# Kernel optimization log

Measured on AMD Instinct MI355X. Metric: run time of the kernel, lower is better.

The kernel has to match this reference:

```python
import math
import jax
import jax.numpy as jnp
from jax import lax

D_MODEL = 1024
BATCH = 8
SEQ = 2048
DEPTH = 2
DEC_BATCH = 128
DEC_SEQ = 4
PAST_LEN = 16384

HEAD_DIM = 64
N_MIXERS = 4
HEADS = D_MODEL // (N_MIXERS * HEAD_DIM)
RET_DK = HEAD_DIM
RET_DV = HEAD_DIM
GLA_DK = HEAD_DIM // 2
GLA_DV = HEAD_DIM
GLA_GATE_RANK = 16
GLA_GATE_NORM = 16.0
HG_DK = HEAD_DIM
HG_DV = HEAD_DIM
GDN_DK = HEAD_DIM
GDN_DV = HEAD_DIM
CONV_W = 4
GDN_CONV_CH = HEADS * (2 * GDN_DK + GDN_DV)
MIX_WIDTH = HEADS * (RET_DV + GLA_DV + HG_DV + GDN_DV)
D_FF = ((8 * D_MODEL // 3 + 127) // 128) * 128
CHUNK = 64
ROPE_BASE = 10000.0
LN_EPS = 1e-5
RMS_EPS = 1e-6
ALPHA = (2.0 * DEPTH) ** 0.25
DEEPNORM_BETA = (8.0 * DEPTH) ** -0.25
N_MOD = 9
MIX_COLS = (
    HEADS * RET_DK, HEADS * RET_DK, HEADS * RET_DV, HEADS * RET_DV,
    HEADS * GLA_DK, HEADS * GLA_DK, HEADS * GLA_DV, GLA_GATE_RANK, HEADS * GLA_DV,
    HEADS * HG_DK, HEADS * HG_DK, HEADS * HG_DV, HEADS * HG_DV,
    GDN_CONV_CH, HEADS, HEADS, HEADS * GDN_DV,
)
IN_COLS = sum(MIX_COLS)


def _layer_norm(x, g, b):
    xf = x.astype(jnp.float32)
    mu = jnp.mean(xf, axis=-1, keepdims=True)
    var = jnp.mean(jnp.square(xf - mu), axis=-1, keepdims=True)
    y = (xf - mu) * lax.rsqrt(var + LN_EPS)
    return (y * g.astype(jnp.float32) + b.astype(jnp.float32)).astype(x.dtype)


def _rms(x, g=None):
    xf = x.astype(jnp.float32)
    y = xf * lax.rsqrt(jnp.mean(jnp.square(xf), axis=-1, keepdims=True) + RMS_EPS)
    return y if g is None else y * g.astype(jnp.float32)


def _l2norm(x):
    xf = x.astype(jnp.float32)
    return xf * lax.rsqrt(jnp.sum(jnp.square(xf), axis=-1, keepdims=True) + RMS_EPS)


def _rotary(x, pos):
    half = x.shape[-1] // 2
    inv = ROPE_BASE ** (-jnp.arange(half, dtype=jnp.float32) / half)
    ang = pos[:, None] * inv[None, :]
    cos = jnp.cos(ang)[None, :, None, :]
    sin = jnp.sin(ang)[None, :, None, :]
    x1, x2 = x[..., :half], x[..., half:]
    return jnp.concatenate([x1 * cos - x2 * sin, x1 * sin + x2 * cos], axis=-1)


def _swiglu(h, wi, wo):
    a, b = jnp.split(h @ wi, 2, axis=-1)
    return (jax.nn.silu(a) * b) @ wo


def _split_cols(t):
    out, start = [], 0
    for w in MIX_COLS:
        out.append(t[..., start:start + w])
        start += w
    return out


def _chunking(T):
    c = min(CHUNK, T)
    return c, -(-T // c) * c


def _prep(t, tp, c):
    t = jnp.swapaxes(t, 1, 2).astype(jnp.float32)
    b, h, T, d = t.shape
    t = jnp.pad(t, ((0, 0), (0, 0), (0, tp - T), (0, 0)))
    return jnp.moveaxis(t.reshape(b, h, tp // c, c, d), 2, 0)


def _unchunk(o, T):
    nc, b, h, c, d = o.shape
    o = jnp.moveaxis(o, 0, 2).reshape(b, h, nc * c, d)[:, :, :T]
    return jnp.swapaxes(o, 1, 2)


def _gla_scan(q, k, v, g, s0):
    T = q.shape[1]
    c, tp = _chunking(T)
    xs = tuple(_prep(t, tp, c) for t in (q, k, v, g))
    causal = jnp.tril(jnp.ones((c, c), dtype=bool))[:, :, None]

    def step(S, inp):
        qc, kc, vc, gc = inp
        G = jnp.cumsum(gc, axis=2)
        diff = G[:, :, :, None, :] - G[:, :, None, :, :]
        decay = jnp.where(causal, jnp.exp(jnp.where(causal, diff, 0.0)), 0.0)
        att = jnp.einsum('bhtd,bhsd,bhtsd->bhts', qc, kc, decay)
        o = att @ vc + (qc * jnp.exp(G)) @ S
        gl = G[:, :, -1:, :]
        S = jnp.exp(gl[:, :, 0, :, None]) * S + jnp.einsum('bhsd,bhsv->bhdv', kc * jnp.exp(gl - G), vc)
        return S, o

    s, o = lax.scan(step, s0.astype(jnp.float32), xs)
    return _unchunk(o, T), s.astype(s0.dtype)


def _gdn_scan(q, k, v, beta, g, s0):
    T = q.shape[1]
    c, tp = _chunking(T)
    xs = tuple(_prep(t, tp, c) for t in (q, k, v, beta[..., None], g[..., None]))
    incl = jnp.tril(jnp.ones((c, c), dtype=bool))
    strict = jnp.tril(jnp.ones((c, c), dtype=bool), -1)
    eye = jnp.eye(c, dtype=jnp.float32)

    def step(S, inp):
        qc, kc, vc, bc, gc = inp
        G = jnp.cumsum(gc, axis=2)
        diff = G - jnp.swapaxes(G, -1, -2)
        L = jnp.where(incl, jnp.exp(jnp.where(incl, diff, 0.0)), 0.0)
        a = jnp.where(strict, bc * (kc @ jnp.swapaxes(kc, -1, -2)) * L, 0.0)
        tm = eye + a
        u = lax.linalg.triangular_solve(tm, bc * vc, left_side=True, lower=True, unit_diagonal=True)
        w = lax.linalg.triangular_solve(tm, bc * jnp.exp(G) * kc, left_side=True, lower=True, unit_diagonal=True)
        delta = u - w @ S
        o = ((qc @ jnp.swapaxes(kc, -1, -2)) * L) @ delta + (qc * jnp.exp(G)) @ S
        gl = G[:, :, -1:, :]
        S = jnp.exp(gl) * S + jnp.swapaxes(kc * jnp.exp(gl - G), -1, -2) @ delta
        return S, o

    s, o = lax.scan(step, s0.astype(jnp.float32), xs)
    return _unchunk(o, T), s.astype(s0.dtype)


def _causal_conv(u, buf, w):
    T = u.shape[1]
    up = jnp.concatenate([buf.astype(u.dtype), u], axis=1)
    out = sum(up[:, i:i + T] * w[i] for i in range(CONV_W))
    return out, up[:, -(CONV_W - 1):].astype(buf.dtype)


def _token_mixing(h, pos, lb_l, st, l, p):
    B, T, _ = h.shape
    f32 = jnp.float32
    ret_s, gla_s, hg_s, gdn_s, conv_s = st
    (rq, rk, rv, rg, aq, ak, av, alr, ag, hq, hf, hi, hg, dqkv, db, da, dg) = _split_cols(h @ p['w_in'][l])
    heads = lambda t: t.reshape(B, T, HEADS, -1)

    q = _rotary(heads(rq).astype(f32), pos)
    k = _rotary(heads(rk).astype(f32), pos) * RET_DK ** -0.5
    ret_decay = jnp.log(1.0 - 2.0 ** (-5.0 - jnp.arange(HEADS, dtype=f32)))
    g = jnp.broadcast_to(ret_decay[:, None], (B, T, HEADS, RET_DK))
    o_ret, ret_s = _gla_scan(q, k, heads(rv), g, ret_s)
    o_ret = _rms(o_ret) * jax.nn.silu(heads(rg).astype(f32))

    gk = jax.nn.log_sigmoid((alr @ p['gla_wg'][l] + p['gla_bg'][l]).astype(f32)) / GLA_GATE_NORM
    o_gla, gla_s = _gla_scan(heads(aq).astype(f32) * GLA_DK ** -0.5, heads(ak), heads(av), heads(gk), gla_s)
    o_gla = _rms(o_gla, p['gla_norm'][l]) * jax.nn.silu(heads(ag).astype(f32))

    zf = heads(hf.astype(f32))
    lbh = lb_l.reshape(HEADS, HG_DK)
    log_f = jnp.log(lbh + (1.0 - lbh) * jax.nn.sigmoid(zf))
    k_h = (1.0 - lbh) * jax.nn.sigmoid(-zf)
    q_h = jax.nn.silu(heads(hq).astype(f32)) * HG_DK ** -0.5
    o_hg, hg_s = _gla_scan(q_h, k_h, heads(hi), log_f, hg_s)
    o_hg = _rms(o_hg, p['hg_norm'][l]) * jax.nn.silu(heads(hg).astype(f32))

    u, conv_s = _causal_conv(dqkv, conv_s, p['gdn_conv'][l])
    u = jax.nn.silu(u)
    uq, uk, uv = jnp.split(u, [HEADS * GDN_DK, 2 * HEADS * GDN_DK], axis=-1)
    q_d = _l2norm(heads(uq)) * GDN_DK ** -0.5
    k_d = _l2norm(heads(uk))
    beta = jax.nn.sigmoid(db.astype(f32))
    g_d = -jnp.exp(p['gdn_a_log'][l].astype(f32)) * jax.nn.softplus(da.astype(f32) + p['gdn_dt_bias'][l].astype(f32))
    o_gdn, gdn_s = _gdn_scan(q_d, k_d, heads(uv), beta, g_d, gdn_s)
    o_gdn = _rms(o_gdn, p['gdn_norm'][l]) * jax.nn.silu(heads(dg).astype(f32))

    o = jnp.concatenate([t.reshape(B, T, -1) for t in (o_ret, o_gla, o_hg, o_gdn)], axis=-1).astype(h.dtype)
    return o @ p['w_out'][l], (ret_s, gla_s, hg_s, gdn_s, conv_s)


def _layer(x, c, pos, l, st, p, lb):
    mod = jax.nn.silu(c) @ p['ada_w'][l] + p['ada_b'][l]
    sh1, sc1, gt1, sh2, sc2, gt2, sh3, sc3, gt3 = jnp.split(mod[:, None, :], N_MOD, axis=-1)
    h = x * (1.0 + sc1) + sh1
    x = _layer_norm(ALPHA * x + 0.5 * (1.0 + gt1) * _swiglu(h, p['ffn1_wi'][l], p['ffn1_wo'][l]),
                    p['ln_g'][l, 0], p['ln_b'][l, 0])
    h = x * (1.0 + sc2) + sh2
    m, new_st = _token_mixing(h, pos, lb[l], st, l, p)
    x = _layer_norm(ALPHA * x + (1.0 + gt2) * m, p['ln_g'][l, 1], p['ln_b'][l, 1])
    h = x * (1.0 + sc3) + sh3
    x = _layer_norm(ALPHA * x + 0.5 * (1.0 + gt3) * _swiglu(h, p['ffn2_wi'][l], p['ffn2_wo'][l]),
                    p['ln_g'][l, 2], p['ln_b'][l, 2])
    return x, new_st


def _trunk(x, c, pos, states, p, lb):
    new = []
    for l in range(DEPTH):
        x, st = _layer(x, c, pos, l, tuple(s[l] for s in states), p, lb)
        new.append(st)
    return x, tuple(jnp.stack([n[i] for n in new]) for i in range(len(states)))


def setup_inputs(seed: int = 0) -> dict:
    key = jax.random.key(seed)
    ks = jax.random.split(key, 32)
    f32 = jnp.float32
    d = D_MODEL

    def nrm(k, shape, s):
        return jax.random.normal(k, shape, f32) * s

    u_a = jax.random.uniform(ks[26], (DEPTH, HEADS), f32, 1.0, 16.0)
    u_dt = jax.random.uniform(ks[27], (DEPTH, HEADS), f32)
    dt = jnp.exp(u_dt * (math.log(0.1) - math.log(0.001)) + math.log(0.001))
    return {
        'x_prompt': nrm(ks[0], (BATCH, SEQ, d), 1.0),
        'x_sample': nrm(ks[1], (DEC_BATCH, DEC_SEQ, d), 1.0),
        'state_ret': nrm(ks[2], (DEPTH, DEC_BATCH, HEADS, RET_DK, RET_DV), 0.5),
        'state_gla': nrm(ks[3], (DEPTH, DEC_BATCH, HEADS, GLA_DK, GLA_DV), 0.5),
        'state_hgrn': nrm(ks[4], (DEPTH, DEC_BATCH, HEADS, HG_DK, HG_DV), 0.5),
        'state_gdn': nrm(ks[5], (DEPTH, DEC_BATCH, HEADS, GDN_DK, GDN_DV), 0.5),
        'state_gdn_conv': nrm(ks[6], (DEPTH, DEC_BATCH, CONV_W - 1, GDN_CONV_CH), 1.0),
        'c_prompt': nrm(ks[7], (BATCH, d), 1.0),
        'c_sample': nrm(ks[8], (DEC_BATCH, d), 1.0),
        'ada_w': nrm(ks[9], (DEPTH, d, N_MOD * d), 0.1 * d ** -0.5),
        'ada_b': nrm(ks[10], (DEPTH, N_MOD * d), 0.02),
        'ln_g': 1.0 + nrm(ks[11], (DEPTH, 3, d), 0.02),
        'ln_b': nrm(ks[12], (DEPTH, 3, d), 0.02),
        'ffn1_wi': nrm(ks[13], (DEPTH, d, 2 * D_FF), d ** -0.5),
        'ffn1_wo': nrm(ks[14], (DEPTH, D_FF, d), D_FF ** -0.5 * DEEPNORM_BETA),
        'ffn2_wi': nrm(ks[15], (DEPTH, d, 2 * D_FF), d ** -0.5),
# ... rest of the reference not shown
```

## Files before the change

### kernel.hip

```cpp
#include <hip/hip_runtime.h>
#include <hip/hip_cooperative_groups.h>
#include <cstdio>
#include <cstdint>
namespace cg = cooperative_groups;
namespace pg8 {
#define PG8_LAS __attribute__((address_space(3)))
typedef unsigned short bf16_t;
typedef short bf16x8 __attribute__((ext_vector_type(8)));
typedef float f32x4 __attribute__((ext_vector_type(4)));
typedef unsigned u32x4 __attribute__((ext_vector_type(4)));
constexpr int BM = 256, BK = 64, HALF = 128, HTB = HALF * BK * 2  , STAGE_BYTES = 8 * HTB, NXCD = 8, WGM = 8;

__host__ __device__ __forceinline__ int lds_byte(int r, int c) { const int st = (r >> 4) * 2 + (c >> 5), rr = r & 15, cc = c & 31, ob = rr * 64 + cc * 2; return st * 1024 + (ob ^ (((ob >> 9) & 1) << 5)); }
__host__ __device__ __forceinline__ void stage_rc(int b, int& R, int& C) { const int st = b / 1024, sb = b % 1024, swz = sb ^ (((sb >> 9) & 1) << 5); R = (st >> 1) * 16 + swz / 64; C = (st & 1) * 32 + (swz % 64) / 2; }
__host__ __device__ __forceinline__ int perm32(int rho) { const int n = rho >> 4, i = rho & 15; return 8 * (i >> 2) + 4 * n + (i & 3); }

struct Unit { int pm, pn, k0, nt; };
struct Gemm { const bf16_t* A; const bf16_t* Bt; int M, N, K; };

struct StaticOrder {
    int nM, nN, nwg, G, c, ntf;
    __host__ __device__ void init(int M, int N, int G_, int c_, int K_ = 1024) { nM = M / BM; nN = N / BM; nwg = nM * nN; G = G_; c = c_; ntf = K_ / BK; }
    __host__ __device__ bool next(int i, Unit& u) const {
        const long L = (long)i * G + c; if (L >= nwg) return false;
// ... 159 lines not shown
        cur = nxt; cA = nA; cB = nB; ++ui;
        if constexpr (ALIGN_EPI) { if (wr == 1) PG8_BAR; }
    }
    PG8_WAIT_V(0);
    if constexpr (!ALIGN_EPI) { if (wr == 0) PG8_BAR; }
    PG8_BAR;
    if constexpr (Epi::AFTER_DRAIN) { E.fused(acc, cur, wr, wc, fr, fq, lds, wid, lane); S.done(cur); }
#undef PG8_SA
#undef PG8_SB
#undef PG8_STAGE
#undef PG8_LDA
#undef PG8_LDB
#undef PG8_MMA
#undef PG8_WAIT_V
#undef PG8_WAIT_L
#undef PG8_BAR
#undef PG8_SCHED
}
}
#define PG8_SP2 true
#define PG8_ALIGN true

constexpr int D = 1024, TP = 2048, BP = 8, BS = 128, TS = 4;
constexpr int MP = BP * TP, MS = BS * TS, M = MP + MS;
constexpr int DFF = 2816, NWI = 2 * DFF, NIN = 3864, NINP = 4096, NMODC = 9216, NB = BP + BS;
constexpr int SBW = 1664, SFW = 392;
constexpr float LN_EPS = 1e-5f, RMS_EPS = 1e-6f;
constexpr float ALPHA = 1.41421356237f;
constexpr int C_RQ = 0, C_RK = 256, C_RV = 512, C_RG = 768, C_AQ = 1024, C_AK = 1152, C_AV = 1280, C_ALR = 1536, C_AG = 1552,
              C_HQ = 1808, C_HF = 2064, C_HI = 2320, C_HG = 2576, C_DQKV = 2832, C_DB = 3600, C_DA = 3604, C_DG = 3608;
constexpr int SB_RQ = 0, SB_RK = 256, SB_AQ = 512, SB_HQ = 640, SB_DQ = 896, SB_DK = 1152, SB_DV = 1408;
constexpr int SF_ADEC = 0, SF_HF = 128, SF_BETA = 384, SF_DDEC = 388;
constexpr size_t O_Y = 0;
constexpr size_t O_PRET = (size_t)M * D;
constexpr size_t O_PGLA = O_PRET + 2ull * BP * 4 * 64 * 64;
constexpr size_t O_PHG = O_PGLA + 2ull * BP * 4 * 32 * 64;
constexpr size_t O_PGDN = O_PHG + 2ull * BP * 4 * 64 * 64;
constexpr size_t O_PCONV = O_PGDN + 2ull * BP * 4 * 64 * 64;
constexpr size_t O_SRET = O_PCONV + 2ull * BP * 3 * 768;
constexpr size_t O_SGLA = O_SRET + 2ull * BS * 4 * 64 * 64;
constexpr size_t O_SHG = O_SGLA + 2ull * BS * 4 * 32 * 64;
constexpr size_t O_SGDN = O_SHG + 2ull * BS * 4 * 64 * 64;
constexpr size_t O_SCONV = O_SGDN + 2ull * BS * 4 * 64 * 64;
constexpr size_t O_END = O_SCONV + 2ull * BS * 3 * 768;

constexpr size_t MiB = 1u << 20;
constexpr size_t WS_ROPE = 1 * MiB;
constexpr size_t WS_AC = 2 * MiB;
constexpr size_t WS_MOD = 3 * MiB;
constexpr size_t WS_W = 13 * MiB;
constexpr size_t W_WI1 = 0, W_WO1 = 11 * MiB, W_WI2 = W_WO1 + 5 * MiB + MiB / 2, W_WO2 = W_WI2 + 11 * MiB, W_WIN = W_WO2 + 5 * MiB + MiB / 2, W_WOUT = W_WIN + 8 * MiB, W_LAYER = 43 * MiB;
constexpr size_t WS_H = WS_W + 2 * W_LAYER;
constexpr size_t WS_BIG = WS_H + 33 * MiB;
constexpr size_t WS_SB = WS_BIG + 132 * MiB;
constexpr size_t WS_SF = WS_SB + 54 * MiB;
constexpr size_t WS_END = WS_SF + 26 * MiB;
static_assert((size_t)M * SBW * 2 <= 54 * MiB && (size_t)M * SFW * 4 <= 26 * MiB && (size_t)M * 4096 * 2 <= 132 * MiB && (size_t)M * D * 2 <= 33 * MiB, "ws map");

constexpr int LDS_BYTES = 147456;
constexpr int NWAVES = 8;

#define GAS __attribute__((address_space(1)))
#define LAS __attribute__((address_space(3)))
typedef unsigned short bf16;
typedef unsigned v4u __attribute__((ext_vector_type(4)));
typedef unsigned v2u __attribute__((ext_vector_type(2)));
typedef float f32x4 __attribute__((ext_vector_type(4)));
typedef float f32x2 __attribute__((ext_vector_type(2)));
#define LDS_WAIT() asm volatile("s_waitcnt lgkmcnt(0)" ::: "memory")

__device__ __forceinline__ float bf2f(unsigned b) { return __uint_as_float(b << 16); }
__device__ __forceinline__ float bflo(unsigned w) { return __uint_as_float(w << 16); }
__device__ __forceinline__ float bfhi(unsigned w) { return __uint_as_float(w & 0xffff0000u); }
__device__ __forceinline__ unsigned pk2(float lo, float hi) { return pg8::cvt_pk_bf16(lo, hi); }
__device__ __forceinline__ float sigmoidf_(float x) { return 1.0f / (1.0f + __expf(-x)); }
__device__ __forceinline__ float siluf_(float x) { return x / (1.0f + __expf(-x)); }
__device__ __forceinline__ float wave_sum(float v) {
#pragma unroll
    for (int o = 1; o < 64; o <<= 1) v += __shfl_xor(v, o);
    return v;
}
template <int CTRL> __device__ __forceinline__ float dppmov(float v) { return __int_as_float(__builtin_amdgcn_update_dpp(0, __float_as_int(v), CTRL, 0xf, 0xf, true)); }
__device__ __forceinline__ float quad_sum(float v) { v += dppmov<0xB1>(v); v += dppmov<0x4E>(v); return v; }
__device__ __forceinline__ float row16_sum(float v) { v += dppmov<0xB1>(v); v += dppmov<0x4E>(v); v += dppmov<0x141>(v); v += dppmov<0x140>(v); return v; }

struct Args { const float* in[28]; float* out; unsigned char* ws; };

struct Ctx {
    int tid, lane, wave, gw, NGW;
    LAS unsigned char* lds;
    float* out; unsigned char* ws;
};
template <class T> __device__ __forceinline__ T* fresh_ptr(T* p) {
    unsigned lo = (unsigned)(uintptr_t)p, hi = (unsigned)((uintptr_t)p >> 32);
    asm volatile("" : "+v"(lo), "+v"(hi));
    lo = __builtin_amdgcn_readfirstlane(lo); hi = __builtin_amdgcn_readfirstlane(hi);
    return (T*)(__attribute__((address_space(1))) T*)(((uintptr_t)hi << 32) | (uintptr_t)lo);
}
__device__ __forceinline__ Ctx make_ctx(const Args& args, LAS unsigned char* lds) {
    Ctx C; int t = threadIdx.x; asm volatile("" : "+v"(t));
    C.tid = t; C.lane = t & 63; C.wave = __builtin_amdgcn_readfirstlane(t >> 6);
    C.gw = (int)blockIdx.x * NWAVES + C.wave; C.NGW = (int)gridDim.x * NWAVES;
    float* op = fresh_ptr(args.out); unsigned char* wp = fresh_ptr(args.ws);
    C.lds = lds; C.out = op; C.ws = wp; return C;
}
__device__ __forceinline__ int batch_of_row(int r) { return r < MP ? (r >> 11) : BP + ((r - MP) >> 2); }


typedef GAS unsigned gu32;
#define RLX_AGENT __ATOMIC_RELAXED, __HIP_MEMORY_SCOPE_AGENT
#define XB_TMO      128
#define XB_XCNT(j)  (256  + 64 * (j))
#define XB_XSUB(j)  (1280 + 64 * (j))
#define XB_XGEN(j)  (2304 + 64 * (j))
#define XB_TOP      3328
#define XB_TOPGEN   3392
#define XCD_BAR_WORDS 3456
#define XB_SPIN_CAP (1u << 18)

__device__ __forceinline__ unsigned xb_ld(unsigned* p)              { return __hip_atomic_load(p, __ATOMIC_RELAXED, __HIP_MEMORY_SCOPE_AGENT); }
__device__ __forceinline__ unsigned xb_add(unsigned* p, unsigned v) { return __hip_atomic_fetch_add(p, v, __ATOMIC_RELAXED, __HIP_MEMORY_SCOPE_AGENT); }
__device__ __forceinline__ unsigned xb_xcc_id() { return (unsigned)__builtin_amdgcn_s_getreg((3 << 11) | 20) & 0xFu; }
#define XB_SPIN(cond, bar) do { unsigned _sp = 0; while (cond) { __builtin_amdgcn_s_sleep(1); \
    if ((++_sp & 255u) == 0u) { if (xb_ld(&(bar)[XB_TMO])) break; if (_sp > XB_SPIN_CAP) { atomicAdd(&(bar)[XB_TMO], 1u); break; } } } } while (0)

struct XcdBarrier {
    unsigned* bar; unsigned x;
    volatile LAS unsigned* st;
};

__device__ __forceinline__ XcdBarrier xcd_barrier_post(unsigned* bar, volatile LAS unsigned* st) {
    XcdBarrier b; b.bar = bar; b.x = xb_xcc_id(); b.st = st;
    if (threadIdx.x == 0) (void)xb_add(&bar[XB_XCNT(b.x)], 1u);
    return b;
}
__device__ __forceinline__ void xcd_barrier_complete(unsigned* bar, unsigned x, unsigned& nloc, unsigned& nx) {
    const unsigned G = gridDim.x * gridDim.y * gridDim.z;
    unsigned sum, cnt, mine, sp = 0u;
    for (;;) {
        sum = 0u; cnt = 0u; mine = 0u;
#pragma unroll
        for (unsigned j = 0; j < 16; ++j) { const unsigned c = xb_ld(&bar[XB_XCNT(j)]); sum += c; cnt += (c > 0u) ? 1u : 0u; mine = (j == x) ? c : mine; }
        if (sum == G) break;
        __builtin_amdgcn_s_sleep(1);
        if ((++sp & 255u) == 0u) { if (xb_ld(&bar[XB_TMO])) break; if (sp > XB_SPIN_CAP) { atomicAdd(&bar[XB_TMO], 1u); break; } }
    }
    nloc = mine > 0u ? mine : 1u; nx = cnt > 0u ? cnt : 1u;
}

__device__ __forceinline__ void xcd_barrier(const XcdBarrier& b) {
    asm volatile("s_waitcnt vmcnt(0)" ::: "memory");
    __syncthreads();
    if (threadIdx.x == 0) {
        unsigned* bar = b.bar;
        __builtin_amdgcn_s_waitcnt(0);
        unsigned nloc = b.st[0], nx = b.st[1];
        if (nloc == 0u) { xcd_barrier_complete(bar, b.x, nloc, nx); b.st[0] = nloc; b.st[1] = nx; }
        const unsigned old = xb_add(&bar[XB_XSUB(b.x)], 1u);
        const unsigned gen = old / nloc;
        if (old + 1u == (gen + 1u) * nloc) {
            __builtin_amdgcn_fence(__ATOMIC_RELEASE, "agent");
            asm volatile("s_waitcnt vmcnt(0)" ::: "memory");
            const unsigned og = xb_add(&bar[XB_TOP], 1u);
            const unsigned tg = og / nx;
            if (og + 1u == (tg + 1u) * nx) xb_add(&bar[XB_TOPGEN], 1u);
            else XB_SPIN(xb_ld(&bar[XB_TOPGEN]) == tg, bar);
// ... 336 lines not shown
    if constexpr (KIND == 0) { qp = sbr + SB_RQ + h * 64 + d0; kp = sbr + SB_RK + h * 64 + d0; ks = SBW; vp = pr + C_RV + h * 64 + v0; vs = NINP; fp = sfr; }
    if constexpr (KIND == 1) { qp = sbr + SB_AQ + h * 32 + d0; kp = pr + C_AK + h * 32 + d0; ks = NINP; vp = pr + C_AV + h * 64 + v0; vs = NINP; fp = sfr + SF_ADEC + h * 32 + d0; }
    if constexpr (KIND == 2) { qp = sbr + SB_HQ + h * 64 + d0; kp = sbr; ks = SBW; vp = pr + C_HI + h * 64 + v0; vs = NINP; fp = sfr + SF_HF + h * 64 + d0; }
    if constexpr (KIND == 3) { qp = sbr + SB_DQ + h * 64 + d0; kp = sbr + SB_DK + h * 64 + d0; ks = SBW; vp = sbr + SB_DV + h * 64 + v0; vs = SBW; fp = sfr + SF_BETA + h; }
    bf16* op = H + (size_t)row0 * D + KIND * 256 + h * 64 + v0;
    const float rdec = 1.0f - exp2f(-5.0f - (float)h);

    float S[DH][R];
#pragma unroll
    for (int dh = 0; dh < DH; ++dh)
#pragma unroll
        for (int vv = 0; vv < R; ++vv) S[dh][vv] = sin ? sin[(size_t)(d0 + dh) * 64 + v0 + vv] : 0.f;

    typedef Raw<KIND, DH, R> RawT;
    RawT A[4];
#pragma unroll
    for (int u = 0; u < 4; ++u) load_tok<KIND, DH, R>(A[u], qp + (size_t)u * SBW, kp + (size_t)u * ks, vp + (size_t)u * vs, fp + (size_t)u * SFW);
    for (int t0 = 0; t0 < T; t0 += 4) {
        RawT B[4];
        const bool more = t0 + 4 < T;
#pragma unroll
        for (int u = 0; u < 4; ++u) { B[u] = A[u]; }
        if (more) {
#pragma unroll
            for (int u = 0; u < 4; ++u) load_tok<KIND, DH, R>(B[u], qp + (size_t)(t0 + 4 + u) * SBW, kp + (size_t)(t0 + 4 + u) * ks, vp + (size_t)(t0 + 4 + u) * vs, fp + (size_t)(t0 + 4 + u) * SFW);
        }
#pragma unroll
        for (int u = 0; u < 4; ++u) {
            const RawT& x = A[u];
            float q[DH], k[DH], v[R];
            q[0] = bflo(x.q[0]); q[1] = bfhi(x.q[0]); if constexpr (DH == 4) { q[2] = bflo(x.q[1]); q[3] = bfhi(x.q[1]); }
            if constexpr (KIND != 2) { k[0] = bflo(x.k[0]); k[1] = bfhi(x.k[0]); if constexpr (DH == 4) { k[2] = bflo(x.k[1]); k[3] = bfhi(x.k[1]); } }
            if constexpr (R == 1) v[0] = bflo(x.v[0]);
            if constexpr (R >= 2) { v[0] = bflo(x.v[0]); v[1] = bfhi(x.v[0]); }
            if constexpr (R == 4) { v[2] = bflo(x.v[1]); v[3] = bfhi(x.v[1]); }
            float o[R];
            if constexpr (KIND == 3) {
                float ks_[R];
#pragma unroll
                for (int vv = 0; vv < R; ++vv) { float p = 0.f;
#pragma unroll
                    for (int dh = 0; dh < DH; ++dh) { S[dh][vv] *= x.de; p += k[dh] * S[dh][vv]; }
                    ks_[vv] = row16_sum(p); }
#pragma unroll
                for (int vv = 0; vv < R; ++vv) { const float uu = x.be * (v[vv] - ks_[vv]); float p = 0.f;
#pragma unroll
                    for (int dh = 0; dh < DH; ++dh) { S[dh][vv] += k[dh] * uu; p += q[dh] * S[dh][vv]; }
                    o[vv] = row16_sum(p); }
            } else {
#pragma unroll
                for (int dh = 0; dh < DH; ++dh) {
                    float dec, kk;
                    if constexpr (KIND == 0) { dec = rdec; kk = k[dh]; }
                    if constexpr (KIND == 1) { dec = x.f[dh]; kk = k[dh]; }
                    if constexpr (KIND == 2) { dec = x.f[dh]; kk = 1.0f - x.f[dh]; }
#pragma unroll
                    for (int vv = 0; vv < R; ++vv) S[dh][vv] = dec * S[dh][vv] + kk * v[vv];
                }
#pragma unroll
                for (int vv = 0; vv < R; ++vv) { float p = 0.f;
#pragma unroll
                    for (int dh = 0; dh < DH; ++dh) p += q[dh] * S[dh][vv];
                    o[vv] = row16_sum(p); }
            }
            if (dl == 0) {
                bf16* o_ = op + (size_t)(t0 + u) * D;
                if constexpr (R == 1) *o_ = (bf16)(pk2(o[0], 0.f) & 0xffffu);
                if constexpr (R == 2) *(unsigned*)o_ = pk2(o[0], o[1]);
                if constexpr (R == 4) *(v2u*)o_ = (v2u){pk2(o[0], o[1]), pk2(o[2], o[3])};
            }
        }
#pragma unroll
        for (int u = 0; u < 4; ++u) A[u] = B[u];
    }
#pragma unroll
    for (int dh = 0; dh < DH; ++dh)
#pragma unroll
        for (int vv = 0; vv < R; ++vv) sout[(size_t)(d0 + dh) * 64 + v0 + vv] = S[dh][vv];
    (void)DK;
}

template <int KIND, int DH, int R>
__device__ __forceinline__ void scan_long(const Ctx& C, LAS float* wl, int row0, int T, int h, int slice, float* sout) {
    constexpr int CT = 16, DK = 16 * DH, NV = 4 * R, UNR = 4;
    constexpr bool HASK = true, GK = (KIND != 2), HASF = (KIND == 1 || KIND == 2), HASB = (KIND == 3);
    constexpr int OQ = 0, OK_ = OQ + CT * DK, OF = OK_ + (HASK ? CT * DK : 0), OV = OF + (HASF ? CT * DK : 0), OB = OV + CT * NV, BUF = OB + (HASB ? CT * 2 : 0);
    const bf16* PROJ = (const bf16*)(C.ws + WS_BIG); const bf16* SB = (const bf16*)(C.ws + WS_SB); const float* SF = (const float*)(C.ws + WS_SF);
    bf16* H = (bf16*)(C.ws + WS_H);
    const int lane = C.lane, dl = lane & 15, rw = lane >> 4;
    const int d0 = dl * DH;
    const int stok = lane >> 2, spart = lane & 3;
    const GAS bf16 *qg, *kg, *vg; const GAS float *fg, *bg; int ks, vs;
    {
        const GAS bf16* sbr = (const GAS bf16*)(SB + (size_t)row0 * SBW); const GAS bf16* pr = (const GAS bf16*)(PROJ + (size_t)row0 * NINP); const GAS float* sfr = (const GAS float*)(SF + (size_t)row0 * SFW);
        const int vcol = slice * NV;
        if constexpr (KIND == 0) { qg = sbr + SB_RQ + h * 64; kg = sbr + SB_RK + h * 64; ks = SBW; vg = pr + C_RV + h * 64 + vcol; vs = NINP; fg = sfr; bg = sfr; }
        if constexpr (KIND == 1) { qg = sbr + SB_AQ + h * 32; kg = pr + C_AK + h * 32; ks = NINP; vg = pr + C_AV + h * 64 + vcol; vs = NINP; fg = sfr + SF_ADEC + h * 32; bg = sfr; }
        if constexpr (KIND == 2) { qg = sbr + SB_HQ + h * 64; kg = sbr; ks = SBW; vg = pr + C_HI + h * 64 + vcol; vs = NINP; fg = sfr + SF_HF + h * 64; bg = sfr; }
        if constexpr (KIND == 3) { qg = sbr + SB_DQ + h * 64; kg = sbr + SB_DK + h * 64; ks = SBW; vg = sbr + SB_DV + h * 64 + vcol; vs = SBW; fg = sfr; bg = sfr + SF_BETA + h; }
    }
    constexpr int QP = DK / 4;
    qg += (size_t)stok * SBW + spart * QP; kg += (size_t)stok * ks + spart * QP; fg += (size_t)stok * SFW + spart * QP;
    vg += (size_t)(lane & 15) * vs; bg += (size_t)(lane & 15) * SFW;
    GAS bf16* op = (GAS bf16*)(H + (size_t)row0 * D + KIND * 256 + h * 64 + slice * NV + rw * R);
    const float rdec = 1.0f - exp2f(-5.0f - (float)h);

    float S[DH][R];
#pragma unroll
    for (int dh = 0; dh < DH; ++dh)
#pragma unroll
        for (int vv = 0; vv < R; ++vv) S[dh][vv] = 0.f;

    struct SR { v4u rq[QP / 8], rk[QP / 8]; f32x4 rf[QP / 4]; unsigned rv[NV / 2]; float rb0, rb1; };
    SR s0, s1; s0.rb0 = s0.rb1 = s1.rb0 = s1.rb1 = 0.f;
    auto stage_load = [&](SR& sr, int c) {
        const size_t t = (size_t)c * CT;
#pragma unroll
        for (int i = 0; i < QP / 8; ++i) { sr.rq[i] = *(const GAS v4u*)(qg + t * SBW + i * 8); if constexpr (GK) sr.rk[i] = *(const GAS v4u*)(kg + t * ks + i * 8); }
        if constexpr (HASF) {
#pragma unroll
            for (int i = 0; i < QP / 4; ++i) sr.rf[i] = *(const GAS f32x4*)(fg + t * SFW + i * 4); }
        if (lane < 16) {
            if constexpr (NV == 4) { const v2u w = *(const GAS v2u*)(vg + t * vs); sr.rv[0] = w.x; sr.rv[1] = w.y; }
            if constexpr (NV == 8) { const v4u w = *(const GAS v4u*)(vg + t * vs); sr.rv[0] = w.x; sr.rv[1] = w.y; sr.rv[2] = w.z; sr.rv[3] = w.w; }
            if constexpr (NV == 16) { const v4u w = *(const GAS v4u*)(vg + t * vs), w2 = *(const GAS v4u*)(vg + t * vs + 8); sr.rv[0] = w.x; sr.rv[1] = w.y; sr.rv[2] = w.z; sr.rv[3] = w.w; sr.rv[4] = w2.x; sr.rv[5] = w2.y; sr.rv[6] = w2.z; sr.rv[7] = w2.w; }
            if constexpr (HASB) { sr.rb0 = bg[t * SFW]; sr.rb1 = bg[t * SFW + 4]; }
        }
    };
    auto stage_write = [&](SR& sr, int b) {
        LAS float* base = wl + b * BUF;
#pragma unroll
        for (int i = 0; i < QP / 8; ++i) {
            LAS float* qd = base + OQ + stok * DK + spart * QP + i * 8;
            *(LAS f32x4*)qd = (f32x4){bflo(sr.rq[i].x), bfhi(sr.rq[i].x), bflo(sr.rq[i].y), bfhi(sr.rq[i].y)}; *(LAS f32x4*)(qd + 4) = (f32x4){bflo(sr.rq[i].z), bfhi(sr.rq[i].z), bflo(sr.rq[i].w), bfhi(sr.rq[i].w)};
            if constexpr (GK) { LAS float* kd = base + OK_ + stok * DK + spart * QP + i * 8;
                *(LAS f32x4*)kd = (f32x4){bflo(sr.rk[i].x), bfhi(sr.rk[i].x), bflo(sr.rk[i].y), bfhi(sr.rk[i].y)}; *(LAS f32x4*)(kd + 4) = (f32x4){bflo(sr.rk[i].z), bfhi(sr.rk[i].z), bflo(sr.rk[i].w), bfhi(sr.rk[i].w)}; }
        }
        if constexpr (HASF) {
#pragma unroll
            for (int i = 0; i < QP / 4; ++i) { *(LAS f32x4*)(base + OF + stok * DK + spart * QP + i * 4) = sr.rf[i];
                if constexpr (KIND == 2) *(LAS f32x4*)(base + OK_ + stok * DK + spart * QP + i * 4) = 1.0f - sr.rf[i]; } }
        if (lane < 16) {
#pragma unroll
            for (int i = 0; i < NV / 2; ++i) { base[OV + lane * NV + 2 * i] = bflo(sr.rv[i]); base[OV + lane * NV + 2 * i + 1] = bfhi(sr.rv[i]); }
            if constexpr (HASB) { base[OB + lane * 2] = sr.rb0; base[OB + lane * 2 + 1] = sr.rb1; }
        }
    };
    static_assert(2 * BUF * 4 <= 32768, "per-wave LDS");
    const int nch = T / CT;
    auto compute = [&](int c, const LAS float* base) {
float okeep[R];
#pragma unroll
        for (int vv = 0; vv < R; ++vv) okeep[vv] = 0.f;
#pragma unroll 1
        for (int ub = 0; ub < CT; ub += UNR)
#pragma unroll
        for (int uu_ = 0; uu_ < UNR; ++uu_) { const int u = ub + uu_;
            float q[DH], k[DH], f[DH], v[R];
            if constexpr (DH == 4) { const f32x4 w = *(const LAS f32x4*)(base + OQ + u * DK + d0); q[0] = w.x; q[1] = w.y; q[2] = w.z; q[3] = w.w; }
            else { const f32x2 w = *(const LAS f32x2*)(base + OQ + u * DK + d0); q[0] = w.x; q[1] = w.y; }
            if constexpr (HASK) {
                if constexpr (DH == 4) { const f32x4 w = *(const LAS f32x4*)(base + OK_ + u * DK + d0); k[0] = w.x; k[1] = w.y; k[2] = w.z; k[3] = w.w; }
                else { const f32x2 w = *(const LAS f32x2*)(base + OK_ + u * DK + d0); k[0] = w.x; k[1] = w.y; } }
            if constexpr (HASF) {
                if constexpr (DH == 4) { const f32x4 w = *(const LAS f32x4*)(base + OF + u * DK + d0); f[0] = w.x; f[1] = w.y; f[2] = w.z; f[3] = w.w; }
                else { const f32x2 w = *(const LAS f32x2*)(base + OF + u * DK + d0); f[0] = w.x; f[1] = w.y; } }
            if constexpr (R == 1) v[0] = base[OV + u * NV + rw];
            if constexpr (R == 2) { const f32x2 w = *(const LAS f32x2*)(base + OV + u * NV + rw * 2); v[0] = w.x; v[1] = w.y; }
            if constexpr (R == 4) { const f32x4 w = *(const LAS f32x4*)(base + OV + u * NV + rw * 4); v[0] = w.x; v[1] = w.y; v[2] = w.z; v[3] = w.w; }
            float o[R];
            if constexpr (KIND == 3) {
                const f32x2 bd = *(const LAS f32x2*)(base + OB + u * 2);
                float ks_[R];
#pragma unroll
                for (int vv = 0; vv < R; ++vv) { float p = 0.f;
#pragma unroll
                    for (int dh = 0; dh < DH; ++dh) { S[dh][vv] *= bd.y; p += k[dh] * S[dh][vv]; }
                    ks_[vv] = row16_sum(p); }
#pragma unroll
                for (int vv = 0; vv < R; ++vv) { const float uu = bd.x * (v[vv] - ks_[vv]); float p = 0.f;
#pragma unroll
                    for (int dh = 0; dh < DH; ++dh) { S[dh][vv] += k[dh] * uu; p += q[dh] * S[dh][vv]; }
                    o[vv] = row16_sum(p); }
            } else {
#pragma unroll
                for (int dh = 0; dh < DH; ++dh) {
                    float dec, kk;
                    if constexpr (KIND == 0) { dec = rdec; kk = k[dh]; }
                    if constexpr (KIND == 1) { dec = f[dh]; kk = k[dh]; }
                    if constexpr (KIND == 2) { dec = f[dh]; kk = k[dh]; }
#pragma unroll
                    for (int vv = 0; vv < R; ++vv) S[dh][vv] = dec * S[dh][vv] + kk * v[vv];
                }
#pragma unroll
                for (int vv = 0; vv < R; ++vv) { float p = 0.f;
#pragma unroll
                    for (int dh = 0; dh < DH; ++dh) p += q[dh] * S[dh][vv];
                    o[vv] = row16_sum(p); }
            }
#pragma unroll
            for (int vv = 0; vv < R; ++vv) okeep[vv] = (dl == u) ? o[vv] : okeep[vv];
        }
        {
            GAS bf16* o_ = op + (size_t)(c * CT + dl) * D;
            if constexpr (R == 1) *o_ = (bf16)(pk2(okeep[0], 0.f) & 0xffffu);
            if constexpr (R == 2) *(GAS unsigned*)o_ = pk2(okeep[0], okeep[1]);
            if constexpr (R == 4) *(GAS v2u*)o_ = (v2u){pk2(okeep[0], okeep[1]), pk2(okeep[2], okeep[3])};
        }
    };
    stage_load(s0, 0); stage_write(s0, 0); stage_load(s1, 1);
#pragma unroll 1
    for (int c = 0; c < nch; c += 2) {
        stage_load(s0, min(c + 2, nch - 1));
        compute(c, wl);
        stage_write(s1, 1);
        stage_load(s1, min(c + 3, nch - 1));
        compute(c + 1, wl + BUF);
        stage_write(s0, 0);
    }
    const int v0 = slice * NV + rw * R;
#pragma unroll
    for (int dh = 0; dh < DH; ++dh)
#pragma unroll
        for (int vv = 0; vv < R; ++vv) sout[(size_t)(d0 + dh) * 64 + v0 + vv] = S[dh][vv];
}

__device__ __forceinline__ void scan_phase(const Args& args, LAS unsigned char* lds_, int l, int mode = 0) {
    const Ctx C = make_ctx(args, lds_);
    constexpr int NLONG = 1024, NSHORT = BS * 144;
    const int slot = C.wave * 256 + (int)blockIdx.x;
    const int nidle = C.NGW - NLONG;
    for (int it = 0;; ++it) {
        int kind, b, h, slice, row0, T; bool isp;
        if (slot < NLONG) { if (it > 0 || mode == 2) break; isp = true; T = TP;
            const int kk_ = slot >> 8, i = slot & 255; kind = kk_ == 0 ? 3 : (kk_ == 1 ? 0 : (kk_ == 2 ? 2 : 1));
            { const int stream = (i & 7) | ((i >> 6) << 3); slice = (i >> 3) & 7; b = stream >> 2; h = stream & 3; }
            row0 = b * TP;
        } else { const int st = (slot - NLONG) + it * nidle; if (st >= NSHORT || mode == 1) break; isp = false; T = TS;
            b = st / 144; int i = st - b * 144;
            if (i < 64) { kind = 3; h = i >> 4; slice = i & 15; }
            else if (i < 96) { i -= 64; kind = 0; h = i >> 3; slice = i & 7; }
            else if (i < 128) { i -= 96; kind = 2; h = i >> 3; slice = i & 7; }
            else { i -= 128; kind = 1; h = i >> 2; slice = i & 3; }
            row0 = MP + b * TS;
        }
        const int nbat = isp ? BP : BS;
        const size_t sidx = (size_t)((l * nbat + b) * 4 + h);
        if (isp) {
            LAS float* wl = (LAS float*)(C.lds + C.wave * 32768);
            if (kind == 0) scan_long<0, 4, 2>(C, wl, row0, T, h, slice, C.out + O_PRET + sidx * 4096);
            else if (kind == 1) scan_long<1, 2, 2>(C, wl, row0, T, h, slice, C.out + O_PGLA + sidx * 2048);
            else if (kind == 2) scan_long<2, 4, 2>(C, wl, row0, T, h, slice, C.out + O_PHG + sidx * 4096);
            else scan_long<3, 4, 2>(C, wl, row0, T, h, slice, C.out + O_PGDN + sidx * 4096);
        } else {
            if (kind == 0) { scan_task<0, 4, 2>(C, row0, T, h, slice, args.in[2] + sidx * 4096, C.out + O_SRET + sidx * 4096); }
            else if (kind == 1) { scan_task<1, 2, 4>(C, row0, T, h, slice, args.in[3] + sidx * 2048, C.out + O_SGLA + sidx * 2048); }
            else if (kind == 2) { scan_task<2, 4, 2>(C, row0, T, h, slice, args.in[4] + sidx * 4096, C.out + O_SHG + sidx * 4096); }
            else { scan_task<3, 4, 1>(C, row0, T, h, slice, args.in[5] + sidx * 4096, C.out + O_SGDN + sidx * 4096); }
        }
    }
}

__device__ __forceinline__ void post_phase(const Args& args, LAS unsigned char* lds_, int l) {
    const Ctx C = make_ctx(args, lds_);
    const bf16* PROJ = (const bf16*)(C.ws + WS_BIG); bf16* H = (bf16*)(C.ws + WS_H);
    const int lane = C.lane, mixer = lane >> 4, cc = (lane & 15) * 16;
    const int gbase = mixer == 0 ? C_RG : mixer == 1 ? C_AG : mixer == 2 ? C_HG : C_DG;
    const float* nw = mixer == 1 ? args.in[24] + l * 64 : mixer == 2 ? args.in[25] + l * 64 : args.in[26] + l * 64;
    float w[16];
#pragma unroll
    for (int i = 0; i < 16; ++i) w[i] = mixer == 0 ? 1.0f : nw[(cc + i) & 63];
    for (int r = C.gw; r < M; r += C.NGW) {
        bf16* hp = H + (size_t)r * D + lane * 16; const bf16* gp = PROJ + (size_t)r * NINP + gbase + cc;
        const v4u a0 = *(const v4u*)hp, a1 = *(const v4u*)(hp + 8);
        const v4u g0 = *(const v4u*)gp, g1 = *(const v4u*)(gp + 8);
        float y[16], g[16];
        const unsigned aw[8] = {a0.x, a0.y, a0.z, a0.w, a1.x, a1.y, a1.z, a1.w}, gw_[8] = {g0.x, g0.y, g0.z, g0.w, g1.x, g1.y, g1.z, g1.w};
        float ss = 0.f;
#pragma unroll
        for (int i = 0; i < 8; ++i) { y[2 * i] = bflo(aw[i]); y[2 * i + 1] = bfhi(aw[i]); g[2 * i] = bflo(gw_[i]); g[2 * i + 1] = bfhi(gw_[i]); ss += y[2 * i] * y[2 * i] + y[2 * i + 1] * y[2 * i + 1]; }
        ss = quad_sum(ss);
        const float rs = rsqrtf(ss * (1.0f / 64.0f) + RMS_EPS);
        unsigned ow[8];
#pragma unroll
        for (int i = 0; i < 8; ++i) ow[i] = pk2(y[2 * i] * rs * w[2 * i] * siluf_(g[2 * i]), y[2 * i + 1] * rs * w[2 * i + 1] * siluf_(g[2 * i + 1]));
        *(v4u*)hp = (v4u){ow[0], ow[1], ow[2], ow[3]}; *(v4u*)(hp + 8) = (v4u){ow[4], ow[5], ow[6], ow[7]};
    }
}

__global__ void __launch_bounds__(NWAVES * 64, 2) mega_fwd(Args args) {
    extern __shared__ __attribute__((aligned(16))) unsigned char lds[];
    cg::grid_group grid = cg::this_grid();
    LAS unsigned char* const LDSP = (LAS unsigned char*)lds;
    const int G = (int)gridDim.x, bx = (int)blockIdx.x;
    if (threadIdx.x < 64) ((LAS unsigned*)(LDSP + MISC_OFF))[threadIdx.x] = 0u;
    __syncthreads();
    (void)xcd_barrier_post((unsigned*)args.ws, (volatile LAS unsigned*)(LDSP + MISC_OFF));
#define FRESH() float* out_ = fresh_ptr(args.out); unsigned char* ws = fresh_ptr(args.ws); \
    float* MOD = (float*)(ws + WS_MOD); bf16* H = (bf16*)(ws + WS_H); bf16* BIG = (bf16*)(ws + WS_BIG); (void)MOD; (void)H; (void)BIG; (void)out_;

    p0_prologue(args, LDSP);
    grid.sync();
    {
        FRESH();
        pg8::Gemm g{(const bf16*)(ws + WS_AC), BIG, 256, 2 * NMODC, D}; pg8::StaticOrder S; S.init(256, 2 * NMODC, G, bx, D);
        pg8::EpiMod E{MOD, args.in[10]};
        pg8::gemm_phase<pg8::EpiMod, pg8::StaticOrder, PG8_ALIGN, PG8_SP2>(LDSP, g, S, E);
    }
    grid_bar(args, LDSP);
    p2_modulate0(args, LDSP);
    grid_bar(args, LDSP);
#pragma unroll 1
    for (int l = 0; l < 2; ++l) {
#pragma unroll 1
        for (int f = 0; f < 2; ++f) {
            if (f == 1) {
                {
                    FRESH();
                    pg8::Gemm g{H, (const bf16*)(ws + WS_W + (size_t)l * W_LAYER + W_WIN), M, NINP, D}; pg8::StaticOrder S; S.init(M, NINP, G, bx, D);
                    pg8::EpiPlain E{BIG, NINP};
                    pg8::gemm_phase<pg8::EpiPlain, pg8::StaticOrder, PG8_ALIGN, PG8_SP2>(LDSP, g, S, E);
                }
                grid_bar(args, LDSP);
                prep_phase(args, LDSP, l);
                grid_bar(args, LDSP);
                scan_phase(args, LDSP, l);
#ifdef PROBE_SCANMODE
                grid_bar(args, LDSP); scan_phase(args, LDSP, l, PROBE_SCANMODE);
#endif
                grid_bar(args, LDSP);
                post_phase(args, LDSP, l);
                grid_bar(args, LDSP);
                {
                    FRESH();
                    pg8::Gemm g{H, (const bf16*)(ws + WS_W + (size_t)l * W_LAYER + W_WOUT), M, D, D}; pg8::SplitOrder S; S.init(D, G, bx);
                    pg8::EpiRes E{out_, (float*)(ws + WS_SB), MOD + (size_t)l * NB * NMODC + 5 * 1024, 1.0f, D / 64};
// ... 49 lines not shown
```

Baseline: 2.951 ms.

## Remap long-scan lanes to 8 key-rows × 8 value columns with packed FMA

Reorganizes the prompt-path recurrent scan so each lane group covers 8 key-dim rows (DH doubled) and one value column, replacing 16-lane row reductions with 8-lane DPP reductions. The state update and readout use packed f32x2 FMAs, LDS operands are software-prefetched one step ahead, and the output flush happens every 8-token sub-block instead of once per 16-token chunk. The double register staging buffer is replaced by a single buffer that is reloaded before each compute. The intent is fewer cross-lane reduction steps and better ALU throughput on the serial scan, at the cost of more registers per lane and less global-load lookahead.

```diff
diff --git a/kernel.hip b/kernel.hip
--- a/kernel.hip
+++ b/kernel.hip
@@ -265,6 +265,7 @@
 }
 template <int CTRL> __device__ __forceinline__ float dppmov(float v) { return __int_as_float(__builtin_amdgcn_update_dpp(0, __float_as_int(v), CTRL, 0xf, 0xf, true)); }
 __device__ __forceinline__ float quad_sum(float v) { v += dppmov<0xB1>(v); v += dppmov<0x4E>(v); return v; }
+__device__ __forceinline__ float row8_sum(float v) { v += dppmov<0xB1>(v); v += dppmov<0x4E>(v); v += dppmov<0x141>(v); return v; }
 __device__ __forceinline__ float row16_sum(float v) { v += dppmov<0xB1>(v); v += dppmov<0x4E>(v); v += dppmov<0x141>(v); v += dppmov<0x140>(v); return v; }
 
 struct Args { const float* in[28]; float* out; unsigned char* ws; };
@@ -767,12 +768,12 @@
 
 template <int KIND, int DH, int R>
 __device__ __forceinline__ void scan_long(const Ctx& C, LAS float* wl, int row0, int T, int h, int slice, float* sout) {
-    constexpr int CT = 16, DK = 16 * DH, NV = 4 * R, UNR = 4;
+    constexpr int CT = 16, LR = 8, DK = LR * DH, NV = (64 / LR) * R, UNR = 8;
     constexpr bool HASK = true, GK = (KIND != 2), HASF = (KIND == 1 || KIND == 2), HASB = (KIND == 3);
     constexpr int OQ = 0, OK_ = OQ + CT * DK, OF = OK_ + (HASK ? CT * DK : 0), OV = OF + (HASF ? CT * DK : 0), OB = OV + CT * NV, BUF = OB + (HASB ? CT * 2 : 0);
     const bf16* PROJ = (const bf16*)(C.ws + WS_BIG); const bf16* SB = (const bf16*)(C.ws + WS_SB); const float* SF = (const float*)(C.ws + WS_SF);
     bf16* H = (bf16*)(C.ws + WS_H);
-    const int lane = C.lane, dl = lane & 15, rw = lane >> 4;
+    const int lane = C.lane, dl = lane & (LR - 1), rw = lane / LR;
     const int d0 = dl * DH;
     const int stok = lane >> 2, spart = lane & 3;
     const GAS bf16 *qg, *kg, *vg; const GAS float *fg, *bg; int ks, vs;
@@ -790,14 +791,13 @@
     GAS bf16* op = (GAS bf16*)(H + (size_t)row0 * D + KIND * 256 + h * 64 + slice * NV + rw * R);
     const float rdec = 1.0f - exp2f(-5.0f - (float)h);
 
-    float S[DH][R];
-#pragma unroll
-    for (int dh = 0; dh < DH; ++dh)
-#pragma unroll
-        for (int vv = 0; vv < R; ++vv) S[dh][vv] = 0.f;
+    static_assert(R == 1, "scan_long: one column per lane row");
+    f32x2 S2[DH / 2];
+#pragma unroll
+    for (int i = 0; i < DH / 2; ++i) S2[i] = (f32x2){0.f, 0.f};
 
     struct SR { v4u rq[QP / 8], rk[QP / 8]; f32x4 rf[QP / 4]; unsigned rv[NV / 2]; float rb0, rb1; };
-    SR s0, s1; s0.rb0 = s0.rb1 = s1.rb0 = s1.rb1 = 0.f;
+    SR s0; s0.rb0 = s0.rb1 = 0.f;
     auto stage_load = [&](SR& sr, int c) {
         const size_t t = (size_t)c * CT;
 #pragma unroll
@@ -833,81 +833,81 @@
     };
     static_assert(2 * BUF * 4 <= 32768, "per-wave LDS");
     const int nch = T / CT;
+    struct Opnd { f32x2 q2[DH / 2], k2[DH / 2], f2[DH / 2]; float v; f32x2 bd; };
+    auto ldop = [&](Opnd& x, const LAS float* base, int u) {
+#pragma unroll
+        for (int i = 0; i < DH / 4; ++i) { const f32x4 w = *(const LAS f32x4*)(base + OQ + u * DK + d0 + 4 * i); x.q2[2 * i] = (f32x2){w.x, w.y}; x.q2[2 * i + 1] = (f32x2){w.z, w.w}; }
+#pragma unroll
+        for (int i = 0; i < DH / 4; ++i) { const f32x4 w = *(const LAS f32x4*)(base + OK_ + u * DK + d0 + 4 * i); x.k2[2 * i] = (f32x2){w.x, w.y}; x.k2[2 * i + 1] = (f32x2){w.z, w.w}; }
+        if constexpr (HASF) {
+#pragma unroll
+            for (int i = 0; i < DH / 4; ++i) { const f32x4 w = *(const LAS f32x4*)(base + OF + u * DK + d0 + 4 * i); x.f2[2 * i] = (f32x2){w.x, w.y}; x.f2[2 * i + 1] = (f32x2){w.z, w.w}; } }
+        x.v = base[OV + u * NV + rw];
+        if constexpr (HASB) x.bd = *(const LAS f32x2*)(base + OB + u * 2);
+    };
     auto compute = [&](int c, const LAS float* base) {
-float okeep[R];
+#pragma unroll 1
+        for (int ub = 0; ub < CT; ub += UNR) {
+        float okeep[R];
 #pragma unroll
         for (int vv = 0; vv < R; ++vv) okeep[vv] = 0.f;
-#pragma unroll 1
-        for (int ub = 0; ub < CT; ub += UNR)
+        Opnd X; X.bd = (f32x2){0.f, 0.f};
+#pragma unroll
+        for (int i = 0; i < DH / 2; ++i) X.f2[i] = (f32x2){0.f, 0.f};
+        ldop(X, base, ub);
 #pragma unroll
         for (int uu_ = 0; uu_ < UNR; ++uu_) { const int u = ub + uu_;
-            float q[DH], k[DH], f[DH], v[R];
-            if constexpr (DH == 4) { const f32x4 w = *(const LAS f32x4*)(base + OQ + u * DK + d0); q[0] = w.x; q[1] = w.y; q[2] = w.z; q[3] = w.w; }
-            else { const f32x2 w = *(const LAS f32x2*)(base + OQ + u * DK + d0); q[0] = w.x; q[1] = w.y; }
-            if constexpr (HASK) {
-                if constexpr (DH == 4) { const f32x4 w = *(const LAS f32x4*)(base + OK_ + u * DK + d0); k[0] = w.x; k[1] = w.y; k[2] = w.z; k[3] = w.w; }
-                else { const f32x2 w = *(const LAS f32x2*)(base + OK_ + u * DK + d0); k[0] = w.x; k[1] = w.y; } }
-            if constexpr (HASF) {
-                if constexpr (DH == 4) { const f32x4 w = *(const LAS f32x4*)(base + OF + u * DK + d0); f[0] = w.x; f[1] = w.y; f[2] = w.z; f[3] = w.w; }
-                else { const f32x2 w = *(const LAS f32x2*)(base + OF + u * DK + d0); f[0] = w.x; f[1] = w.y; } }
-            if constexpr (R == 1) v[0] = base[OV + u * NV + rw];
-            if constexpr (R == 2) { const f32x2 w = *(const LAS f32x2*)(base + OV + u * NV + rw * 2); v[0] = w.x; v[1] = w.y; }
-            if constexpr (R == 4) { const f32x4 w = *(const LAS f32x4*)(base + OV + u * NV + rw * 4); v[0] = w.x; v[1] = w.y; v[2] = w.z; v[3] = w.w; }
-            float o[R];
+            Opnd Y = X;
+            if (uu_ + 1 < UNR) ldop(Y, base, u + 1);
+            f32x2 (&q2)[DH / 2] = X.q2; f32x2 (&k2)[DH / 2] = X.k2; f32x2 (&f2)[DH / 2] = X.f2; const float vv_ = X.v; const f32x2 bd = X.bd;
+            float o[1];
             if constexpr (KIND == 3) {
-                const f32x2 bd = *(const LAS f32x2*)(base + OB + u * 2);
-                float ks_[R];
-#pragma unroll
-                for (int vv = 0; vv < R; ++vv) { float p = 0.f;
-#pragma unroll
-                    for (int dh = 0; dh < DH; ++dh) { S[dh][vv] *= bd.y; p += k[dh] * S[dh][vv]; }
-                    ks_[vv] = row16_sum(p); }
-#pragma unroll
-                for (int vv = 0; vv < R; ++vv) { const float uu = bd.x * (v[vv] - ks_[vv]); float p = 0.f;
-#pragma unroll
-                    for (int dh = 0; dh < DH; ++dh) { S[dh][vv] += k[dh] * uu; p += q[dh] * S[dh][vv]; }
-                    o[vv] = row16_sum(p); }
+                f32x2 a = k2[0] * S2[0];
+#pragma unroll
+                for (int i = 1; i < DH / 2; ++i) a = __builtin_elementwise_fma(k2[i], S2[i], a);
+                const float ks_ = row8_sum(a.x + a.y) * bd.y;
+                const float uu = bd.x * (vv_ - ks_);
+                const f32x2 de2 = (f32x2){bd.y, bd.y}, uu2 = (f32x2){uu, uu};
+#pragma unroll
+                for (int i = 0; i < DH / 2; ++i) S2[i] = __builtin_elementwise_fma(S2[i], de2, k2[i] * uu2);
             } else {
-#pragma unroll
-                for (int dh = 0; dh < DH; ++dh) {
-                    float dec, kk;
-                    if constexpr (KIND == 0) { dec = rdec; kk = k[dh]; }
-                    if constexpr (KIND == 1) { dec = f[dh]; kk = k[dh]; }
-                    if constexpr (KIND == 2) { dec = f[dh]; kk = k[dh]; }
-#pragma unroll
-                    for (int vv = 0; vv < R; ++vv) S[dh][vv] = dec * S[dh][vv] + kk * v[vv];
+                const f32x2 v2 = (f32x2){vv_, vv_};
+#pragma unroll
+                for (int i = 0; i < DH / 2; ++i) {
+                    f32x2 dec2;
+                    if constexpr (KIND == 0) dec2 = (f32x2){rdec, rdec}; else dec2 = f2[i];
+                    S2[i] = __builtin_elementwise_fma(S2[i], dec2, k2[i] * v2);
                 }
-#pragma unroll
-                for (int vv = 0; vv < R; ++vv) { float p = 0.f;
-#pragma unroll
-                    for (int dh = 0; dh < DH; ++dh) p += q[dh] * S[dh][vv];
-                    o[vv] = row16_sum(p); }
-            }
-#pragma unroll
-            for (int vv = 0; vv < R; ++vv) okeep[vv] = (dl == u) ? o[vv] : okeep[vv];
+            }
+            { f32x2 a = q2[0] * S2[0];
+#pragma unroll
+              for (int i = 1; i < DH / 2; ++i) a = __builtin_elementwise_fma(q2[i], S2[i], a);
+              o[0] = row8_sum(a.x + a.y); }
+#pragma unroll
+            for (int vv = 0; vv < R; ++vv) okeep[vv] = (dl == uu_) ? o[vv] : okeep[vv];
+            X = Y;
         }
         {
-            GAS bf16* o_ = op + (size_t)(c * CT + dl) * D;
+            GAS bf16* o_ = op + (size_t)(c * CT + ub + dl) * D;
             if constexpr (R == 1) *o_ = (bf16)(pk2(okeep[0], 0.f) & 0xffffu);
             if constexpr (R == 2) *(GAS unsigned*)o_ = pk2(okeep[0], okeep[1]);
             if constexpr (R == 4) *(GAS v2u*)o_ = (v2u){pk2(okeep[0], okeep[1]), pk2(okeep[2], okeep[3])};
         }
+        }
     };
-    stage_load(s0, 0); stage_write(s0, 0); stage_load(s1, 1);
+    stage_load(s0, 0); stage_write(s0, 0);
 #pragma unroll 1
     for (int c = 0; c < nch; c += 2) {
+        stage_load(s0, min(c + 1, nch - 1));
+        compute(c, wl);
+        stage_write(s0, 1);
         stage_load(s0, min(c + 2, nch - 1));
-        compute(c, wl);
-        stage_write(s1, 1);
-        stage_load(s1, min(c + 3, nch - 1));
         compute(c + 1, wl + BUF);
         stage_write(s0, 0);
     }
     const int v0 = slice * NV + rw * R;
 #pragma unroll
-    for (int dh = 0; dh < DH; ++dh)
-#pragma unroll
-        for (int vv = 0; vv < R; ++vv) sout[(size_t)(d0 + dh) * 64 + v0 + vv] = S[dh][vv];
+    for (int i = 0; i < DH / 2; ++i) { sout[(size_t)(d0 + 2 * i) * 64 + v0] = S2[i].x; sout[(size_t)(d0 + 2 * i + 1) * 64 + v0] = S2[i].y; }
 }
 
 __device__ __forceinline__ void scan_phase(const Args& args, LAS unsigned char* lds_, int l, int mode = 0) {
@@ -933,10 +933,10 @@
         const size_t sidx = (size_t)((l * nbat + b) * 4 + h);
         if (isp) {
             LAS float* wl = (LAS float*)(C.lds + C.wave * 32768);
-            if (kind == 0) scan_long<0, 4, 2>(C, wl, row0, T, h, slice, C.out + O_PRET + sidx * 4096);
-            else if (kind == 1) scan_long<1, 2, 2>(C, wl, row0, T, h, slice, C.out + O_PGLA + sidx * 2048);
-            else if (kind == 2) scan_long<2, 4, 2>(C, wl, row0, T, h, slice, C.out + O_PHG + sidx * 4096);
-            else scan_long<3, 4, 2>(C, wl, row0, T, h, slice, C.out + O_PGDN + sidx * 4096);
+            if (kind == 0) scan_long<0, 8, 1>(C, wl, row0, T, h, slice, C.out + O_PRET + sidx * 4096);
+            else if (kind == 1) scan_long<1, 4, 1>(C, wl, row0, T, h, slice, C.out + O_PGLA + sidx * 2048);
+            else if (kind == 2) scan_long<2, 8, 1>(C, wl, row0, T, h, slice, C.out + O_PHG + sidx * 4096);
+            else scan_long<3, 8, 1>(C, wl, row0, T, h, slice, C.out + O_PGDN + sidx * 4096);
         } else {
             if (kind == 0) { scan_task<0, 4, 2>(C, row0, T, h, slice, args.in[2] + sidx * 4096, C.out + O_SRET + sidx * 4096); }
             else if (kind == 1) { scan_task<1, 2, 4>(C, row0, T, h, slice, args.in[3] + sidx * 2048, C.out + O_SGLA + sidx * 2048); }
```

Measured after the change: 2.909 ms. No clear change (-1.4%).
